# Performance work log

Hardware: AMD Instinct MI355X
Metric: run time of the kernel (lower is better)

Reference implementation:

```python
import jax, jax.numpy as jnp
from jax import lax
import numpy as np

D_MODEL = 1024
BATCH = 16
SEQ = 2048
DEPTH = 2
DEC_BATCH = 32
DEC_SEQ = 64

CHUNK = 64
N_EVEN = (DEPTH + 1) // 2
N_ODD = DEPTH // 2
EPS = 1e-6
A_HEADS = 16
A_KV_HEADS = 4
A_HEAD_DIM = 64
A_GROUP = A_HEADS // A_KV_HEADS
A_WIDTH = A_HEADS * A_HEAD_DIM
WINDOW = 128
WIN_CHUNKS = -(-WINDOW // CHUNK)
WIN_ROWS = WIN_CHUNKS * CHUNK
B_HEADS = 4
B_DK = 128
B_DV = 256
B_WIDTH = B_HEADS * B_DV
B_LOWRANK = 16
B_GATE_NORM = 16.0
C_WIDTH = 1536
C_BLOCKS = 8
C_BLOCK = C_WIDTH // C_BLOCKS
CONV_W = 4
LRU_C = 8.0
MIX_EVEN = A_WIDTH + B_WIDTH
SPLIT_EVEN = (A_WIDTH, A_KV_HEADS * A_HEAD_DIM, A_KV_HEADS * A_HEAD_DIM,
              B_HEADS * B_DK, B_HEADS * B_DK, B_WIDTH, B_LOWRANK, MIX_EVEN)
IN_EVEN = sum(SPLIT_EVEN)
IN_ODD = 2 * C_WIDTH


def _rmsnorm(x, g):
    xf = x.astype(jnp.float32)
    y = xf * lax.rsqrt(jnp.mean(xf * xf, axis=-1, keepdims=True) + EPS) * g.astype(jnp.float32)
    return y.astype(x.dtype)


def _split(z, sizes):
    offs = [int(o) for o in np.cumsum(sizes)[:-1]]
    return jnp.split(z, offs, axis=-1)


def _alibi_slopes():
    return 2.0 ** (-8.0 * jnp.arange(1, A_HEADS + 1, dtype=jnp.float32) / A_HEADS)


def _band(t):
    b, tl = t.shape[:2]
    nc = tl // CHUNK
    tp = jnp.pad(t, ((0, 0), (WIN_ROWS, 0), (0, 0), (0, 0)))
    tp = tp.reshape(b, nc + WIN_CHUNKS, CHUNK, t.shape[2], t.shape[3])
    return jnp.concatenate([tp[:, w:w + nc] for w in range(WIN_CHUNKS + 1)], axis=2)


def _sink_alibi_attention(qb, kb, vb, key_ok, sinks):
    lq, lk = qb.shape[2], kb.shape[2]
    s = jnp.einsum('bnikgd,bnjkd->bnkgij', qb, kb).astype(jnp.float32) * (A_HEAD_DIM ** -0.5)
    dist = jnp.abs(WIN_ROWS + jnp.arange(lq)[:, None] - jnp.arange(lk)[None, :]).astype(jnp.float32)
    slopes = _alibi_slopes().reshape(A_KV_HEADS, A_GROUP)
    s = s - slopes[:, :, None, None] * dist
    s = jnp.where(key_ok[None, :, None, None, None, :], s, jnp.float32(-1e30))
    sk = jnp.broadcast_to(sinks.astype(jnp.float32).reshape(A_KV_HEADS, A_GROUP)[:, :, None, None],
                          s.shape[:-1] + (1,))
    p = jax.nn.softmax(jnp.concatenate([s, sk], axis=-1), axis=-1)[..., :-1]
    o = jnp.einsum('bnkgij,bnjkd->bnikgd', p.astype(vb.dtype), vb)
    return o


def _gla(q, k, v, g, s0, blk):
    b, tl, h, dk = q.shape
    dv = v.shape[-1]
    n = tl // blk
    q = q.astype(jnp.float32).reshape(b, n, blk, h, dk)
    k = k.astype(jnp.float32).reshape(b, n, blk, h, dk)
    v = v.astype(jnp.float32).reshape(b, n, blk, h, dv)
    G = jnp.cumsum(g.reshape(b, n, blk, h, dk), axis=2)
    g_last = G[:, :, -1]
    qg = q * jnp.exp(G)
    kg = k * jnp.exp(-G)
    a = jnp.einsum('bnihd,bnjhd->bnhij', qg, kg)
    a = jnp.where(jnp.tril(jnp.ones((blk, blk), bool)), a, 0.0)
    o = jnp.einsum('bnhij,bnjhe->bnihe', a, v)
    kd = k * jnp.exp(g_last[:, :, None] - G)
    ds = jnp.einsum('bnjhd,bnjhe->bnhde', kd, v)

    def step(S, inp):
        dec, d = inp
        return jnp.exp(dec)[..., None] * S + d, S

    s_fin, s_in = lax.scan(step, s0, (jnp.moveaxis(g_last, 1, 0), jnp.moveaxis(ds, 1, 0)))
    o = o + jnp.einsum('bnihd,bnhde->bnihe', qg, jnp.moveaxis(s_in, 0, 1))
    return o.reshape(b, tl, h, dv), s_fin


def _even_layer(x, past, norm_g, w_in, w_lr, b_lr, sinks, gla_g, w_out):
    b, tl, _ = x.shape
    h = _rmsnorm(x, norm_g)
    z = h @ w_in
    aq, ak, av, bq, bk, bv, blr, gate = _split(z, SPLIT_EVEN)
    aq = aq.reshape(b, tl, A_KV_HEADS, A_GROUP, A_HEAD_DIM)
    ak = ak.reshape(b, tl, A_KV_HEADS, A_HEAD_DIM)
    av = av.reshape(b, tl, A_KV_HEADS, A_HEAD_DIM)
    if past is None:
        nc = tl // CHUNK
        qb = aq.reshape(b, nc, CHUNK, A_KV_HEADS, A_GROUP, A_HEAD_DIM)
        kb, vb = _band(ak), _band(av)
        key_pos = (jnp.arange(nc)[:, None] - WIN_CHUNKS) * CHUNK + jnp.arange(WIN_ROWS + CHUNK)[None, :]
        key_ok = key_pos >= 0
        new_k, new_v = ak[:, -WIN_ROWS:], av[:, -WIN_ROWS:]
        s0 = jnp.zeros((b, B_HEADS, B_DK, B_DV), jnp.float32)
        blk = CHUNK
    else:
        ck, cv, s0 = past
        qb = aq[:, None]
        kb = jnp.concatenate([ck.astype(ak.dtype), ak], axis=1)[:, None]
        vb = jnp.concatenate([cv.astype(av.dtype), av], axis=1)[:, None]
        key_ok = jnp.ones((1, WIN_ROWS + tl), bool)
        new_k, new_v = ak, av
        blk = tl
    ao = _sink_alibi_attention(qb, kb, vb, key_ok, sinks).reshape(b, tl, A_WIDTH)
    glog = jax.nn.log_sigmoid((blr @ w_lr + b_lr).astype(jnp.float32)) / B_GATE_NORM
    bo, s_new = _gla(bq.reshape(b, tl, B_HEADS, B_DK) * (B_DK ** -0.5),
                     bk.reshape(b, tl, B_HEADS, B_DK),
                     bv.reshape(b, tl, B_HEADS, B_DV),
                     glog.reshape(b, tl, B_HEADS, B_DK),
                     s0.astype(jnp.float32), blk)
    bo = _rmsnorm(bo, gla_g).reshape(b, tl, B_WIDTH).astype(x.dtype)
    y = jnp.concatenate([ao.astype(x.dtype), bo], axis=-1) * jax.nn.silu(gate)
    return x + y @ w_out, new_k, new_v, s_new


def _blockdiag(u, w, bias):
    b, tl = u.shape[:2]
    y = jnp.einsum('btnc,ncd->btnd', u.reshape(b, tl, C_BLOCKS, C_BLOCK), w)
    return y.reshape(b, tl, C_WIDTH) + bias


def _lin_comb(l, r):
    a1, b1 = l
    a2, b2 = r
    return a1 * a2, a2 * b1 + b2


def _odd_layer(x, hist, h0, norm_g, w_in, conv_w, conv_b, w_ra, b_ra, w_ri, b_ri, lam, w_out):
    b, tl, _ = x.shape
    h = _rmsnorm(x, norm_g)
    xb, gate = _split(h @ w_in, (C_WIDTH, C_WIDTH))
    xp = jnp.concatenate([hist.astype(xb.dtype), xb], axis=1)
    u = sum(xp[:, j:j + tl] * conv_w[j] for j in range(CONV_W)) + conv_b
    new_conv = xp[:, -(CONV_W - 1):]
    rg = jax.nn.sigmoid(_blockdiag(u, w_ra, b_ra).astype(jnp.float32))
    ig = jax.nn.sigmoid(_blockdiag(u, w_ri, b_ri).astype(jnp.float32))
    log_a = -LRU_C * rg * jax.nn.softplus(-lam.astype(jnp.float32))
    a = jnp.exp(log_a)
    bterm = jnp.sqrt(-jnp.expm1(2.0 * log_a)) * ig * u.astype(jnp.float32)
    bterm = bterm.at[:, 0].add(a[:, 0] * h0.astype(jnp.float32))
    _, hs = lax.associative_scan(_lin_comb, (a, bterm), axis=1)
    y = hs.astype(x.dtype) * jax.nn.silu(gate)
    return x + y @ w_out, new_conv, hs[:, -1]


def setup_inputs(seed: int = 0) -> dict:
    key = jax.random.key(seed)
    ks = jax.random.split(key, 32)
    f32 = jnp.float32
    nrm = lambda k, s, sc: jax.random.normal(k, s, f32) * sc
    u = jax.random.uniform(ks[26], (N_ODD, C_WIDTH), f32, 0.9, 0.999) ** (1.0 / LRU_C)
    return {
        "x_prompt": nrm(ks[0], (BATCH, SEQ, D_MODEL), 1.0),
        "x_sample": nrm(ks[1], (DEC_BATCH, DEC_SEQ, D_MODEL), 1.0),
        "cache_swa_k": nrm(ks[2], (N_EVEN, DEC_BATCH, WIN_ROWS, A_KV_HEADS, A_HEAD_DIM), 1.0),
        "cache_swa_v": nrm(ks[3], (N_EVEN, DEC_BATCH, WIN_ROWS, A_KV_HEADS, A_HEAD_DIM), 1.0),
        "state_gla": nrm(ks[4], (N_EVEN, DEC_BATCH, B_HEADS, B_DK, B_DV), 1.0),
        "cache_conv": nrm(ks[5], (N_ODD, DEC_BATCH, CONV_W - 1, C_WIDTH), 1.0),
        "state_lru": nrm(ks[6], (N_ODD, DEC_BATCH, C_WIDTH), 1.0),
        "norm_even": 1.0 + nrm(ks[7], (N_EVEN, D_MODEL), 0.02),
        "w_in_even": nrm(ks[8], (N_EVEN, D_MODEL, IN_EVEN), D_MODEL ** -0.5),
        "w_gate_lr": nrm(ks[9], (N_EVEN, B_LOWRANK, B_HEADS * B_DK), B_LOWRANK ** -0.5),
        "b_gate_lr": nrm(ks[10], (N_EVEN, B_HEADS * B_DK), 0.1),
        "sinks": nrm(ks[11], (N_EVEN, A_HEADS), 0.5),
        "gla_norm": 1.0 + nrm(ks[12], (N_EVEN, B_DV), 0.02),
        "w_out_even": nrm(ks[13], (N_EVEN, MIX_EVEN, D_MODEL), MIX_EVEN ** -0.5),
        "norm_odd": 1.0 + nrm(ks[14], (N_ODD, D_MODEL), 0.02),
        "w_in_odd": nrm(ks[15], (N_ODD, D_MODEL, IN_ODD), D_MODEL ** -0.5),
        "conv_w": nrm(ks[16], (N_ODD, CONV_W, C_WIDTH), CONV_W ** -0.5),
        "conv_b": nrm(ks[17], (N_ODD, C_WIDTH), 0.02),
        "w_rg_a": nrm(ks[18], (N_ODD, C_BLOCKS, C_BLOCK, C_BLOCK), C_BLOCK ** -0.5),
        "b_rg_a": nrm(ks[19], (N_ODD, C_WIDTH), 0.02),
        "w_rg_i": nrm(ks[20], (N_ODD, C_BLOCKS, C_BLOCK, C_BLOCK), C_BLOCK ** -0.5),
        "b_rg_i": nrm(ks[21], (N_ODD, C_WIDTH), 0.02),
        "lru_lambda": jnp.log(u / (1.0 - u)),
        "w_out_odd": nrm(ks[22], (N_ODD, C_WIDTH, D_MODEL), C_WIDTH ** -0.5),
        "norm_final": 1.0 + nrm(ks[23], (D_MODEL,), 0.02),
    }


def reference(x_prompt, x_sample, cache_swa_k, cache_swa_v, state_gla, cache_conv, state_lru,
              norm_even, w_in_even, w_gate_lr, b_gate_lr, sinks, gla_norm, w_out_even,
              norm_odd, w_in_odd, conv_w, conv_b, w_rg_a, b_rg_a, w_rg_i, b_rg_i, lru_lambda,
              w_out_odd, norm_final):
    xp, xs = x_prompt, x_sample
    pk, pv, pg, pc, pl = [], [], [], [], []
    sk, sv, sg, sc, sl = [], [], [], [], []
    for layer in range(DEPTH):
        if layer % 2 == 0:
            e = layer // 2
            wts = (norm_even[e], w_in_even[e], w_gate_lr[e], b_gate_lr[e], sinks[e], gla_norm[e], w_out_even[e])
            xp, k_, v_, s_ = _even_layer(xp, None, *wts)
            pk.append(k_); pv.append(v_); pg.append(s_)
            xs, k_, v_, s_ = _even_layer(xs, (cache_swa_k[e], cache_swa_v[e], state_gla[e]), *wts)
            sk.append(k_); sv.append(v_); sg.append(s_)
        else:
            o = layer // 2
            wts = (norm_odd[o], w_in_odd[o], conv_w[o], conv_b[o], w_rg_a[o], b_rg_a[o],
                   w_rg_i[o], b_rg_i[o], lru_lambda[o], w_out_odd[o])
            hist0 = jnp.zeros((xp.shape[0], CONV_W - 1, C_WIDTH), xp.dtype)
            h00 = jnp.zeros((xp.shape[0], C_WIDTH), jnp.float32)
            xp, c_, l_ = _odd_layer(xp, hist0, h00, *wts)
            pc.append(c_); pl.append(l_)
            xs, c_, l_ = _odd_layer(xs, cache_conv[o], state_lru[o], *wts)
            sc.append(c_); sl.append(l_)
    y_prompt = _rmsnorm(xp, norm_final)
    y_sample = _rmsnorm(xs, norm_final)
    new_swa_k_prompt = jnp.stack(pk)
    new_swa_v_prompt = jnp.stack(pv)
    new_gla_prompt = jnp.stack(pg)
    new_conv_prompt = jnp.stack(pc)
    new_lru_prompt = jnp.stack(pl)
    new_swa_k_sample = jnp.stack(sk)
    new_swa_v_sample = jnp.stack(sv)
    new_gla_sample = jnp.stack(sg)
    new_conv_sample = jnp.stack(sc)
    new_lru_sample = jnp.stack(sl)
    return (y_prompt, y_sample, new_swa_k_prompt, new_swa_v_prompt, new_gla_prompt, new_conv_prompt,
            new_lru_prompt, new_swa_k_sample, new_swa_v_sample, new_gla_sample, new_conv_sample,
            new_lru_sample)
```

## Files before the change

### kernel.hip

```cpp
#include <hip/hip_runtime.h>
#include <hip/hip_cooperative_groups.h>
#include <cstdio>
namespace cg = cooperative_groups;

#ifndef ONE_LAUNCH
#define ONE_LAUNCH 1
#endif

#define LAS __attribute__((address_space(3)))
typedef unsigned short bf16_t;
typedef short bf16x8 __attribute__((ext_vector_type(8)));
typedef short bf16x4 __attribute__((ext_vector_type(4)));
typedef float f32x4 __attribute__((ext_vector_type(4)));
typedef unsigned u32x4 __attribute__((ext_vector_type(4)));
typedef unsigned u32x2 __attribute__((ext_vector_type(2)));

constexpr int T_P = 32768, T_S = 2048, T = T_P + T_S, DM = 1024;
constexpr int NE_PAD = 6144;
constexpr int LDS_BYTES = 159744;
constexpr int NTHR = 512;
constexpr float EPS = 1e-6f;

constexpr size_t WS_WINE = 0;
constexpr size_t WS_WOUTE = WS_WINE + (size_t)NE_PAD * 1024 * 2;
// ... 110 lines not shown
        for (int b = 0; b < 2; ++b)
#pragma unroll
            for (int m = 0; m < 4; ++m)
#pragma unroll
                for (int n = 0; n < 2; ++n) acc[a][b][m][n] = (f32x4){0.f, 0.f, 0.f, 0.f};
    bf16x8 At[4][2], B0[2][2], B1[2][2];
    const char* cA = (const char*)g.A + (size_t)cur.pm * tstep; const char* cB = (const char*)g.Bt + (size_t)cur.pn * tstep;
    PG8_STAGE(PG8_SB(0, 0), cB, voffB); PG8_STAGE(PG8_SA(0, 0), cA, voffA); PG8_STAGE(PG8_SB(0, 1), cB + hstep, voffB); PG8_STAGE(PG8_SA(0, 1), cA + hstep, voffA);
    if (wr == 1) PG8_BAR;
    PG8_WAIT_V(4); PG8_BAR;
    PG8_STAGE(PG8_SB(1, 0), cB + kstep, voffB); PG8_STAGE(PG8_SA(1, 0), cA + kstep, voffA); PG8_STAGE(PG8_SB(1, 1), cB + hstep + kstep, voffB);
    PG8_WAIT_V(6); PG8_BAR;
    for (;;) {
        const bool has_next = S.next(ui + 1, nxt);
        const char* nA = has_next ? (const char*)g.A + (size_t)nxt.pm * tstep : cA; const char* nB = has_next ? (const char*)g.Bt + (size_t)nxt.pn * tstep : cB;
        for (int t = 0; t < nt; t += 2) {
            const bool last = (t == nt - 2);
            const char* a1 = cA + (size_t)(t + 1) * kstep;
            const char* a2 = last ? nA : cA + (size_t)(t + 2) * kstep; const char* b2 = last ? nB : cB + (size_t)(t + 2) * kstep;
            const char* a3 = a2 + kstep; const char* b3 = b2 + kstep;
            PG8_LDB(B0, 0, 0); PG8_SCHED; PG8_LDA(At, 0, 0); PG8_STAGE(PG8_SA(1, 1), a1 + hstep, voffA);
            PG8_WAIT_L(8); PG8_BAR; PG8_WAIT_L(0); PG8_MMA(0, 0, At, B0); PG8_BAR; PG8_SCHED;
            PG8_LDB(B1, 0, 1); PG8_STAGE(PG8_SB(0, 0), b2, voffB);
            PG8_BAR; PG8_WAIT_L(0); PG8_MMA(0, 1, At, B1); PG8_BAR;
            PG8_LDA(At, 0, 1); PG8_STAGE(PG8_SA(0, 0), a2, voffA);
            PG8_BAR; PG8_WAIT_L(0); PG8_MMA(1, 0, At, B0); PG8_BAR; PG8_SCHED;
            PG8_STAGE(PG8_SB(0, 1), b2 + hstep, voffB);
            PG8_WAIT_V(6); PG8_BAR; PG8_MMA(1, 1, At, B1); PG8_BAR;
            PG8_LDB(B0, 1, 0); PG8_SCHED; PG8_LDA(At, 1, 0); PG8_STAGE(PG8_SA(0, 1), a2 + hstep, voffA);
            PG8_WAIT_L(8); PG8_BAR; PG8_WAIT_L(0); PG8_MMA(0, 0, At, B0); PG8_BAR; PG8_SCHED;
            PG8_LDB(B1, 1, 1); PG8_STAGE(PG8_SB(1, 0), b3, voffB);
            PG8_BAR; PG8_WAIT_L(0); PG8_MMA(0, 1, At, B1); PG8_BAR;
            PG8_LDA(At, 1, 1); PG8_STAGE(PG8_SA(1, 0), a3, voffA);
            PG8_BAR; PG8_WAIT_L(0); PG8_MMA(1, 0, At, B0); PG8_BAR; PG8_SCHED;
            PG8_STAGE(PG8_SB(1, 1), b3 + hstep, voffB);
            PG8_WAIT_V(6); PG8_BAR; PG8_MMA(1, 1, At, B1); PG8_BAR;
        }
        E(acc, cur, wr, wc, fr, fq);
        if (!has_next) break;
#pragma unroll
        for (int a = 0; a < 2; ++a)
#pragma unroll
            for (int b = 0; b < 2; ++b)
#pragma unroll
                for (int m = 0; m < 4; ++m)
#pragma unroll
                    for (int n = 0; n < 2; ++n) acc[a][b][m][n] = (f32x4){0.f, 0.f, 0.f, 0.f};
        cur = nxt; cA = nA; cB = nB; ++ui;
    }
    PG8_WAIT_V(0);
    if (wr == 0) PG8_BAR;
    PG8_BAR;
#undef PG8_SA
#undef PG8_SB
#undef PG8_STAGE
#undef PG8_LDA
#undef PG8_LDB
#undef PG8_MMA
#undef PG8_WAIT_V
#undef PG8_WAIT_L
#undef PG8_BAR
#undef PG8_SCHED
}
}

typedef f32x4 AccT[2][2][4][2];

struct EpiInEven {
    static constexpr bool PERM = true;
    unsigned char* ws; float* out; const float* rstd; const float* blr_b;
    __device__ __forceinline__ void operator()(const AccT& acc, const pg8::Unit& u, int wr, int wc, int fr, int fq) const {
        const int pn = u.pn;
        bf16_t* base; int ld, coff; float sc = 1.f;
        if (pn < 4) { base = (bf16_t*)(ws + WS_Q); ld = 1024; coff = pn * 256; sc = 0.125f; }
        else if (pn == 4) { base = (bf16_t*)(ws + WS_K); ld = 256; coff = 0; }
        else if (pn == 5) { base = (bf16_t*)(ws + WS_V); ld = 256; coff = 0; }
        else if (pn < 8) { base = (bf16_t*)(ws + WS_BQ); ld = 512; coff = (pn - 6) * 256; sc = 0.08838834764831845f; }
        else if (pn < 10) { base = (bf16_t*)(ws + WS_BK); ld = 512; coff = (pn - 8) * 256; }
        else if (pn < 14) { base = (bf16_t*)(ws + WS_BV); ld = 1024; coff = (pn - 10) * 256; }
        else if (pn < 22) { base = (bf16_t*)(ws + WS_GATE); ld = 2048; coff = (pn - 14) * 256; }
        else { base = (bf16_t*)(ws + WS_BLR); ld = 512; coff = (pn - 22) * 256; }
        const int row0 = u.pm * 256 + wr * 64 + fr;
        const int ct = wc * 32 + 8 * fq;
        if (pn >= 22) {
#pragma unroll
            for (int ai = 0; ai < 2; ++ai)
#pragma unroll
                for (int m = 0; m < 4; ++m) {
                    const int row = row0 + ai * 128 + m * 16; const float rs = rstd[row];
#pragma unroll
                    for (int bj = 0; bj < 2; ++bj) {
                        const int cg = coff + ct + bj * 128;
                        const f32x4 b0 = *(const f32x4*)(blr_b + cg), b1 = *(const f32x4*)(blr_b + cg + 4);
                        f32x4 x0 = acc[ai][bj][m][0] * rs + b0, x1 = acc[ai][bj][m][1] * rs + b1;
#pragma unroll
                        for (int j = 0; j < 4; ++j) { x0[j] = (fminf(x0[j], 0.f) - __logf(1.f + __expf(-fabsf(x0[j])))) * (1.f / 16.f); x1[j] = (fminf(x1[j], 0.f) - __logf(1.f + __expf(-fabsf(x1[j])))) * (1.f / 16.f); }
                        u32x4 w; w.x = cvt_pk_bf16(x0[0], x0[1]); w.y = cvt_pk_bf16(x0[2], x0[3]); w.z = cvt_pk_bf16(x1[0], x1[1]); w.w = cvt_pk_bf16(x1[2], x1[3]);
                        *(u32x4*)(base + (size_t)row * 512 + cg) = w;
                    }
                }
            return;
        }
        const bool kv = (pn == 4 || pn == 5);
        float* okv_p = out + (pn == 4 ? O_KP : O_VP); float* okv_s = out + (pn == 4 ? O_KS : O_VS);
#pragma unroll
        for (int ai = 0; ai < 2; ++ai)
#pragma unroll
            for (int m = 0; m < 4; ++m) {
                const int row = row0 + ai * 128 + m * 16; const float rs = rstd[row] * sc;
                bf16_t* rowp = base + (size_t)row * ld + coff + ct;
                float* orow = nullptr;
                if (kv) {
                    if (row >= T_P) orow = okv_s + (size_t)(row - T_P) * 256;
                    else { const int b = row >> 11, t = row & 2047; if (t >= 1920) orow = okv_p + (size_t)(b * 128 + t - 1920) * 256; }
                }
#pragma unroll
                for (int bj = 0; bj < 2; ++bj) {
                    const f32x4 v0 = acc[ai][bj][m][0] * rs, v1 = acc[ai][bj][m][1] * rs;
                    u32x4 w; w.x = cvt_pk_bf16(v0[0], v0[1]); w.y = cvt_pk_bf16(v0[2], v0[3]); w.z = cvt_pk_bf16(v1[0], v1[1]); w.w = cvt_pk_bf16(v1[2], v1[3]);
                    *(u32x4*)(rowp + bj * 128) = w;
                    if (kv && orow) { *(f32x4*)(orow + bj * 128 + ct) = v0; *(f32x4*)(orow + bj * 128 + ct + 4) = v1; }
                }
            }
    }
};

template <bool WRITE_BF>
struct EpiOutRes {
    static constexpr bool PERM = false;
    const float* xin_p; const float* xin_s; float* xo; bf16_t* xb; float* rowsq;
    __device__ __forceinline__ void operator()(const AccT& acc, const pg8::Unit& u, int wr, int wc, int fr, int fq) const {
        const int row0 = u.pm * 256 + wr * 64 + fr, col0 = u.pn * 256 + wc * 32 + 4 * fq;
#pragma unroll
        for (int ai = 0; ai < 2; ++ai)
#pragma unroll
            for (int m = 0; m < 4; ++m) {
                const int row = row0 + ai * 128 + m * 16;
                const float* xr = (row < T_P) ? xin_p + (size_t)row * 1024 : xin_s + (size_t)(row - T_P) * 1024;
                float ss = 0.f;
#pragma unroll
                for (int bj = 0; bj < 2; ++bj)
#pragma unroll
                    for (int n = 0; n < 2; ++n) {
                        const int col = col0 + bj * 128 + n * 16;
                        const f32x4 v = acc[ai][bj][m][n] + *(const f32x4*)(xr + col);
                        *(f32x4*)(xo + (size_t)row * 1024 + col) = v;
                        if (WRITE_BF) { u32x2 w; w.x = cvt_pk_bf16(v[0], v[1]); w.y = cvt_pk_bf16(v[2], v[3]); *(u32x2*)(xb + (size_t)row * 1024 + col) = w; }
                        ss += v[0] * v[0] + v[1] * v[1] + v[2] * v[2] + v[3] * v[3];
                    }
                ss += __shfl_xor(ss, 16); ss += __shfl_xor(ss, 32);
                if (fq == 0) atomicAdd(rowsq + row, ss);
            }
    }
};

struct EpiInOdd {
    static constexpr bool PERM = true;
    bf16_t* z2; const float* rowsq;
    __device__ __forceinline__ void operator()(const AccT& acc, const pg8::Unit& u, int wr, int wc, int fr, int fq) const {
        const int row0 = u.pm * 256 + wr * 64 + fr, col0 = u.pn * 256 + wc * 32 + 8 * fq;
#pragma unroll
        for (int ai = 0; ai < 2; ++ai)
#pragma unroll
            for (int m = 0; m < 4; ++m) {
                const int row = row0 + ai * 128 + m * 16; const float rs = rsqrtf(rowsq[row] * (1.f / 1024.f) + EPS);
#pragma unroll
                for (int bj = 0; bj < 2; ++bj) {
                    const f32x4 v0 = acc[ai][bj][m][0] * rs, v1 = acc[ai][bj][m][1] * rs;
                    u32x4 w; w.x = cvt_pk_bf16(v0[0], v0[1]); w.y = cvt_pk_bf16(v0[2], v0[3]); w.z = cvt_pk_bf16(v1[0], v1[1]); w.w = cvt_pk_bf16(v1[2], v1[3]);
                    *(u32x4*)(z2 + (size_t)row * 3072 + col0 + bj * 128) = w;
                }
            }
    }
};

template <int MODE>
__device__ __forceinline__ void transpose_w(const float* __restrict__ src, int K, int Nsrc, bf16_t* __restrict__ dst, int Ndst, const float* __restrict__ gain, long gtid, long gsz) {
    const long total = (long)(K / 8) * Ndst;
#pragma unroll 4
    for (long it = gtid; it < total; it += gsz) {
        const int n = (int)(it % Ndst), k8 = (int)(it / Ndst);
        int sc = n;
        if (MODE == 1) { if (n < 3584) sc = n; else sc = n + 16; }
        u32x4 w = {0u, 0u, 0u, 0u};
        if (sc >= 0) {
            const float* s = src + (size_t)(k8 * 8) * Nsrc + sc;
            float v0 = s[0], v1 = s[(size_t)Nsrc], v2 = s[(size_t)2 * Nsrc], v3 = s[(size_t)3 * Nsrc], v4 = s[(size_t)4 * Nsrc], v5 = s[(size_t)5 * Nsrc], v6 = s[(size_t)6 * Nsrc], v7 = s[(size_t)7 * Nsrc];
            if (gain) { const f32x4 g0 = *(const f32x4*)(gain + k8 * 8), g1 = *(const f32x4*)(gain + k8 * 8 + 4); v0 *= g0[0]; v1 *= g0[1]; v2 *= g0[2]; v3 *= g0[3]; v4 *= g1[0]; v5 *= g1[1]; v6 *= g1[2]; v7 *= g1[3]; }
            w.x = cvt_pk_bf16(v0, v1); w.y = cvt_pk_bf16(v2, v3); w.z = cvt_pk_bf16(v4, v5); w.w = cvt_pk_bf16(v6, v7);
        }
        *(u32x4*)(dst + (size_t)n * K + k8 * 8) = w;
    }
}

__device__ __forceinline__ void phase0(const Params& p) {
    unsigned char* ws = p.ws;
    const long gtid = (long)blockIdx.x * NTHR + threadIdx.x, gsz = (long)gridDim.x * NTHR;
    transpose_w<1>(p.in[8], 1024, 5648, (bf16_t*)(ws + WS_WINE), 5632, p.in[7], gtid, gsz);
    for (long it = gtid; it < 128L * 512; it += gsz) {
        const int n = (int)(it & 511), k8 = (int)(it >> 9);
        float wl[16];
#pragma unroll
        for (int r = 0; r < 16; ++r) wl[r] = p.in[9][r * 512 + n];
        float v[8];
#pragma unroll
        for (int i = 0; i < 8; ++i) {
            const float* wr_ = p.in[8] + (size_t)(k8 * 8 + i) * 5648 + 3584;
            float a = 0.f;
#pragma unroll
            for (int r4 = 0; r4 < 4; ++r4) { const f32x4 x = *(const f32x4*)(wr_ + r4 * 4); a += x[0] * wl[r4 * 4] + x[1] * wl[r4 * 4 + 1] + x[2] * wl[r4 * 4 + 2] + x[3] * wl[r4 * 4 + 3]; }
            v[i] = a * p.in[7][k8 * 8 + i];
        }
        u32x4 w; w.x = cvt_pk_bf16(v[0], v[1]); w.y = cvt_pk_bf16(v[2], v[3]); w.z = cvt_pk_bf16(v[4], v[5]); w.w = cvt_pk_bf16(v[6], v[7]);
        *(u32x4*)((bf16_t*)(ws + WS_WINE) + (size_t)(5632 + n) * 1024 + k8 * 8) = w;
    }
    transpose_w<0>(p.in[13], 2048, 1024, (bf16_t*)(ws + WS_WOUTE), 1024, nullptr, gtid, gsz);
    transpose_w<0>(p.in[15], 1024, 3072, (bf16_t*)(ws + WS_WINO), 3072, p.in[14], gtid, gsz);
    transpose_w<0>(p.in[23], 1536, 1024, (bf16_t*)(ws + WS_WOUTO), 1024, nullptr, gtid, gsz);
    for (int nb = 0; nb < 8; ++nb) {
        transpose_w<0>(p.in[18] + nb * 192 * 192, 192, 192, (bf16_t*)(ws + WS_WA) + nb * 192 * 192, 192, nullptr, gtid, gsz);
        transpose_w<0>(p.in[20] + nb * 192 * 192, 192, 192, (bf16_t*)(ws + WS_WI) + nb * 192 * 192, 192, nullptr, gtid, gsz);
    }
    { float* z = (float*)(ws + WS_RSQ1); const long nz = (long)T * 2; for (long i = gtid; i < nz; i += gsz) z[i] = 0.f; }
    const int lane = threadIdx.x & 63; const int gw = (int)(gtid >> 6), nw = (int)(gsz >> 6);
    bf16_t* xb = (bf16_t*)(ws + WS_XB); float* rstd = (float*)(ws + WS_RSTD0);
#pragma unroll 4
    for (int row = gw; row < T; row += nw) {
        const float* xr = (row < T_P) ? p.in[0] + (size_t)row * 1024 : p.in[1] + (size_t)(row - T_P) * 1024;
        float ss = 0.f;
#pragma unroll
        for (int i = 0; i < 4; ++i) {
            const f32x4 v = *(const f32x4*)(xr + i * 256 + lane * 4);
            ss += v[0] * v[0] + v[1] * v[1] + v[2] * v[2] + v[3] * v[3];
            u32x2 w; w.x = cvt_pk_bf16(v[0], v[1]); w.y = cvt_pk_bf16(v[2], v[3]);
            *(u32x2*)(xb + (size_t)row * 1024 + i * 256 + lane * 4) = w;
        }
#pragma unroll
        for (int o = 32; o >= 1; o >>= 1) ss += __shfl_xor(ss, o);
        if (lane == 0) rstd[row] = rsqrtf(ss * (1.f / 1024.f) + EPS);
    }
}

__device__ __forceinline__ void attn_item(const Params& p, LAS unsigned char* L, int item, bf16_t* Yd, int ldd) {
    unsigned char* ws = p.ws;
    const int tid = threadIdx.x, lane = tid & 63, w = tid >> 6, r16 = lane & 15, q4 = lane >> 4;
    LAS bf16_t* Ks = (LAS bf16_t*)L;
    LAS bf16_t* Vs = (LAS bf16_t*)(L + 192 * 72 * 2);
    const unsigned vbase = (unsigned)(size_t)L + 192u * 72u * 2u;
// ... 421 lines not shown
                *(LAS u32x4*)(U + (4 * tq + tk) * 200 + cgp * 8) = uw;
            }
            if (more) {
#pragma unroll
                for (int r = 0; r < 7; ++r) xr[r] = *(const u32x4*)(Z2 + (unsigned)((r0 + 64 + 4 * tq - 3 + r) * 3072u + chc));
            }
        }
        lds_barrier();
        if (spend) { *(u32x4*)(Y2 + (unsigned)((sr + ot0) * 1536u + och0)) = so0; if (o1) *(u32x4*)(Y2 + (unsigned)((sr + ot1) * 1536u + och1)) = so1; }
        f32x4 ga[3], gi[3];
#pragma unroll
        for (int cp = 0; cp < 3; ++cp) { ga[cp] = (f32x4){0.f, 0.f, 0.f, 0.f}; gi[cp] = (f32x4){0.f, 0.f, 0.f, 0.f}; }
#pragma unroll 2
        for (int ks = 0; ks < 6; ++ks) {
            const bf16x8 uf = *(const LAS bf16x8*)(U + (mt * 16 + r16) * 200 + ks * 32 + q4 * 8);
#pragma unroll
            for (int cp = 0; cp < 3; ++cp) {
                const int ct = pg * 3 + cp;
                const bf16x8 wa = *(const LAS bf16x8*)(Wl + (ct * 16 + r16) * 200 + ks * 32 + q4 * 8), wi = *(const LAS bf16x8*)(Wl + (96 + ct * 16 + r16) * 200 + ks * 32 + q4 * 8);
                ga[cp] = MFMA16(uf, wa, ga[cp]); gi[cp] = MFMA16(uf, wi, gi[cp]);
            }
        }
#pragma unroll
        for (int cp = 0; cp < 3; ++cp) {
            const int cl = (pg * 3 + cp) * 16 + r16;
#pragma unroll
            for (int jj = 0; jj < 4; ++jj) {
                const int t = mt * 16 + q4 * 4 + jj;
                const float rg = sigmf(ga[cp][jj] + bra[cp]), ig = sigmf(gi[cp][jj] + bri[cp]);
                const float z = rg * sp[cp];
                const float a = __expf(-z);
                const float z2 = z + z;
                const float om = (z2 < 0.05f) ? z2 * (1.f - z2 * (0.5f - z2 * (0.16666667f - z2 * 0.041666668f))) : 1.f - a * a;
                const float uu = bf2f(U[t * 200 + hf * 96 + cl]);
                Aa[t * 96 + cl] = a; Bb[t * 96 + cl] = __builtin_amdgcn_sqrtf(om) * ig * uu;
            }
        }
        lds_barrier();
        if (cthr) {
            float P = 1.f, H = 0.f;
#pragma unroll
            for (int t = 0; t < 16; ++t) { const float a = Aa[(sseg * 16 + t) * 96 + sch]; H = a * H + Bb[(sseg * 16 + t) * 96 + sch]; P *= a; }
            SP[sseg * 96 + sch] = P; SH[sseg * 96 + sch] = H;
        }
        lds_barrier();
        if (cthr) {
            float hh = HC[(ci & 1) * 96 + sch];
#pragma unroll
            for (int sg = 0; sg < 3; ++sg) if (sg < sseg) hh = SP[sg * 96 + sch] * hh + SH[sg * 96 + sch];
#pragma unroll
            for (int t = 0; t < 16; ++t) { hh = Aa[(sseg * 16 + t) * 96 + sch] * hh + Bb[(sseg * 16 + t) * 96 + sch]; Bb[(sseg * 16 + t) * 96 + sch] = hh; }
            if (sseg == 3) HC[((ci + 1) & 1) * 96 + sch] = hh;
        }
        lds_barrier();
        {
            const f32x4 h0 = *(const LAS f32x4*)(Bb + ot0 * 96 + og0 * 8), h1 = *(const LAS f32x4*)(Bb + ot0 * 96 + og0 * 8 + 4);
            u32x4 o;
            o.x = cvt_pk_bf16(h0[0] * siluf(bflo(pg0.x)), h0[1] * siluf(bfhi(pg0.x)));
            o.y = cvt_pk_bf16(h0[2] * siluf(bflo(pg0.y)), h0[3] * siluf(bfhi(pg0.y)));
            o.z = cvt_pk_bf16(h1[0] * siluf(bflo(pg0.z)), h1[1] * siluf(bfhi(pg0.z)));
            o.w = cvt_pk_bf16(h1[2] * siluf(bflo(pg0.w)), h1[3] * siluf(bfhi(pg0.w)));
            so0 = o;
            if (more) pg0 = *(const u32x4*)(Z2 + (unsigned)((r0 + 64 + ot0) * 3072u + 1536 + och0));
        }
        if (o1) {
            const f32x4 h0 = *(const LAS f32x4*)(Bb + ot1 * 96 + og1 * 8), h1 = *(const LAS f32x4*)(Bb + ot1 * 96 + og1 * 8 + 4);
            u32x4 o;
            o.x = cvt_pk_bf16(h0[0] * siluf(bflo(pg1.x)), h0[1] * siluf(bfhi(pg1.x)));
            o.y = cvt_pk_bf16(h0[2] * siluf(bflo(pg1.y)), h0[3] * siluf(bfhi(pg1.y)));
            o.z = cvt_pk_bf16(h1[0] * siluf(bflo(pg1.z)), h1[1] * siluf(bfhi(pg1.z)));
            o.w = cvt_pk_bf16(h1[2] * siluf(bflo(pg1.w)), h1[3] * siluf(bfhi(pg1.w)));
            so1 = o;
            if (more) pg1 = *(const u32x4*)(Z2 + (unsigned)((r0 + 64 + ot1) * 3072u + 1536 + och1));
        }
        sr = r0; spend = true;
        lds_barrier();
    }
    if (spend) { *(u32x4*)(Y2 + (unsigned)((sr + ot0) * 1536u + och0)) = so0; if (o1) *(u32x4*)(Y2 + (unsigned)((sr + ot1) * 1536u + och1)) = so1; }
    if (tid < 96) p.out[(smp ? O_LS : O_LP) + (size_t)b * 1536 + nb * 192 + hf * 96 + tid] = HC[(nch & 1) * 96 + tid];
    lds_barrier();
}

__device__ __forceinline__ void phase6(const Params& p, LAS unsigned char* L) {
    for (int it = blockIdx.x; it < 768; it += gridDim.x) lru_item(p, L, it);
}

__device__ __forceinline__ void phase8(const Params& p) {
    const float* rsq = (const float*)(p.ws + WS_RSQ2); const float* g = p.in[24]; float* y = p.out;
    const long gtid = (long)blockIdx.x * NTHR + threadIdx.x, gsz = (long)gridDim.x * NTHR;
    const long total = (long)T * 256;
    for (long it = gtid; it < total; it += gsz) {
        const long row = it >> 8; const int c4 = (int)(it & 255) * 4;
        const float rs = rsqrtf(rsq[row] * (1.f / 1024.f) + EPS);
        const f32x4 v = *(const f32x4*)(y + row * 1024 + c4), gv = *(const f32x4*)(g + c4);
        *(f32x4*)(y + row * 1024 + c4) = v * rs * gv;
    }
}


#define XB_TMO      128
#define XB_XCNT(j)  (256  + 64 * (j))
#define XB_XSUB(j)  (1280 + 64 * (j))
#define XB_XGEN(j)  (2304 + 64 * (j))
#define XB_TOP      3328
#define XB_TOPGEN   3392
#define XCD_BAR_WORDS 3456
#define XB_SPIN_CAP (1u << 18)
__device__ __forceinline__ unsigned xb_ld(unsigned* p)              { return __hip_atomic_load(p, __ATOMIC_RELAXED, __HIP_MEMORY_SCOPE_AGENT); }
__device__ __forceinline__ unsigned xb_add(unsigned* p, unsigned v) { return __hip_atomic_fetch_add(p, v, __ATOMIC_RELAXED, __HIP_MEMORY_SCOPE_AGENT); }
__device__ __forceinline__ unsigned xb_xcc_id() { return (unsigned)__builtin_amdgcn_s_getreg((3 << 11) | 20) & 0xFu; }
#define XB_SPIN(cond, bar) do { unsigned _sp = 0; while (cond) { __builtin_amdgcn_s_sleep(1); \
    if ((++_sp & 255u) == 0u) { if (xb_ld(&(bar)[XB_TMO])) break; if (_sp > XB_SPIN_CAP) { atomicAdd(&(bar)[XB_TMO], 1u); break; } } } } while (0)
struct XcdBarrier { unsigned* bar; unsigned x; volatile LAS unsigned* st; };
__device__ __forceinline__ XcdBarrier xcd_barrier_post(unsigned* bar, volatile LAS unsigned* st) {
    XcdBarrier b; b.bar = bar; b.x = xb_xcc_id(); b.st = st;
    if (threadIdx.x == 0) (void)xb_add(&bar[XB_XCNT(b.x)], 1u);
    return b;
}
__device__ __forceinline__ void xcd_barrier_complete(unsigned* bar, unsigned x, unsigned& nloc, unsigned& nx) {
    const unsigned G = gridDim.x * gridDim.y * gridDim.z;
    unsigned sum, cnt, mine, sp = 0u;
    for (;;) {
        sum = 0u; cnt = 0u; mine = 0u;
#pragma unroll
        for (unsigned j = 0; j < 16; ++j) { const unsigned c = xb_ld(&bar[XB_XCNT(j)]); sum += c; cnt += (c > 0u) ? 1u : 0u; mine = (j == x) ? c : mine; }
        if (sum == G) break;
        __builtin_amdgcn_s_sleep(1);
        if ((++sp & 255u) == 0u) { if (xb_ld(&bar[XB_TMO])) break; if (sp > XB_SPIN_CAP) { atomicAdd(&bar[XB_TMO], 1u); break; } }
    }
    nloc = mine > 0u ? mine : 1u; nx = cnt > 0u ? cnt : 1u;
}
__device__ __forceinline__ void xcd_barrier(const XcdBarrier& b) {
    asm volatile("s_waitcnt vmcnt(0)" ::: "memory");
    __syncthreads();
    if (threadIdx.x == 0) {
        unsigned* bar = b.bar;
        __builtin_amdgcn_s_waitcnt(0);
        unsigned nloc = b.st[0], nx = b.st[1];
        if (nloc == 0u) { xcd_barrier_complete(bar, b.x, nloc, nx); b.st[0] = nloc; b.st[1] = nx; }
        const unsigned old = xb_add(&bar[XB_XSUB(b.x)], 1u);
        const unsigned gen = old / nloc;
        if (old + 1u == (gen + 1u) * nloc) {
            __builtin_amdgcn_fence(__ATOMIC_RELEASE, "agent");
            asm volatile("s_waitcnt vmcnt(0)" ::: "memory");
            const unsigned og = xb_add(&bar[XB_TOP], 1u);
            const unsigned tg = og / nx;
            if (og + 1u == (tg + 1u) * nx) xb_add(&bar[XB_TOPGEN], 1u);
            else XB_SPIN(xb_ld(&bar[XB_TOPGEN]) == tg, bar);
            __builtin_amdgcn_fence(__ATOMIC_ACQUIRE, "agent");
            xb_add(&bar[XB_XGEN(b.x)], 1u);
            asm volatile("s_waitcnt vmcnt(0)" ::: "memory");
        } else {
            XB_SPIN(xb_ld(&bar[XB_XGEN(b.x)]) == gen, bar);
            __builtin_amdgcn_fence(__ATOMIC_ACQUIRE, "agent");
            asm volatile("s_waitcnt vmcnt(0)" ::: "memory");
        }
    }
    __syncthreads();
}

__global__ void __launch_bounds__(NTHR) mega(Params p) {
    extern __shared__ __attribute__((aligned(16))) unsigned char lds_raw[];
    LAS unsigned char* L = (LAS unsigned char*)lds_raw;
    cg::grid_group grid = cg::this_grid();
    unsigned char* ws = p.ws;
    const int lo = p.ph_lo, hi = p.ph_hi;
    LAS unsigned* stw = (LAS unsigned*)(L + (LDS_BYTES - 16));
    if (threadIdx.x < 4) stw[threadIdx.x] = 0u;
    __syncthreads();
    const XcdBarrier xb = xcd_barrier_post((unsigned*)(ws + WS_BAR), (volatile LAS unsigned*)stw);
#ifndef PHMASK
#define PHMASK 0x1ff
#endif
#define IN(k) (((PHMASK >> (k)) & 1) && lo <= (k) && (k) < hi)
#define SEAM(k) do { if (IN(k) && IN((k) + 1)) { if ((k) == 0) grid.sync(); else xcd_barrier(xb); } } while (0)
    if (IN(0)) phase0(p);
    SEAM(0);
    if (IN(1)) {
        pg8::Gemm g{(const bf16_t*)(ws + WS_XB), (const bf16_t*)(ws + WS_WINE), T, NE_PAD, 1024};
        pg8::StaticOrder S; S.init(T, NE_PAD, gridDim.x, blockIdx.x);
        EpiInEven E{ws, p.out, (const float*)(ws + WS_RSTD0), p.in[10]};
        pg8::gemm_phase<EpiInEven>(L, g, S, E);
    }
    SEAM(1);
    if (IN(2)) { phase2a(p, L); xcd_barrier(xb); phase2b(p, L); }
    SEAM(2);
    if (IN(3)) phase3(p);
    SEAM(3);
    if (IN(4)) {
        pg8::Gemm g{(const bf16_t*)(ws + WS_GATE), (const bf16_t*)(ws + WS_WOUTE), T, 1024, 2048};
        pg8::StaticOrder S; S.init(T, 1024, gridDim.x, blockIdx.x);
        EpiOutRes<true> E{p.in[0], p.in[1], p.out, (bf16_t*)(ws + WS_XB), (float*)(ws + WS_RSQ1)};
        pg8::gemm_phase<EpiOutRes<true>>(L, g, S, E);
    }
    SEAM(4);
    if (IN(5)) {
        pg8::Gemm g{(const bf16_t*)(ws + WS_XB), (const bf16_t*)(ws + WS_WINO), T, 3072, 1024};
        pg8::StaticOrder S; S.init(T, 3072, gridDim.x, blockIdx.x);
        EpiInOdd E{(bf16_t*)(ws + WS_Z2), (const float*)(ws + WS_RSQ1)};
        pg8::gemm_phase<EpiInOdd>(L, g, S, E);
    }
    SEAM(5);
    if (IN(6)) phase6(p, L);
    SEAM(6);
    if (IN(7)) {
        pg8::Gemm g{(const bf16_t*)(ws + WS_Y2), (const bf16_t*)(ws + WS_WOUTO), T, 1024, 1536};
        pg8::StaticOrder S; S.init(T, 1024, gridDim.x, blockIdx.x);
        EpiOutRes<false> E{p.out, p.out + (size_t)T_P * 1024, p.out, nullptr, (float*)(ws + WS_RSQ2)};
        pg8::gemm_phase<EpiOutRes<false>>(L, g, S, E);
    }
    SEAM(7);
    if (IN(8)) phase8(p);
#undef IN
#undef SEAM
}

extern "C" void kernel_launch(void* const* d_in, const int* in_sizes, int n_in, void* d_out, int out_size, void* d_ws, size_t ws_size, hipStream_t stream) {
    static int grid_blocks = 0;
    if (grid_blocks == 0) {
        if (n_in != 25 || (size_t)out_size != O_END || ws_size < WS_TOTAL) { fprintf(stderr, "kernel_launch: unexpected shapes n_in %d out %d ws %zu (need %zu)\n", n_in, out_size, ws_size, (size_t)WS_END); grid_blocks = -1; return; }
        int dev = 0, cus = 0, per_cu = 0;
        (void)hipGetDevice(&dev);
        (void)hipDeviceGetAttribute(&cus, hipDeviceAttributeMultiprocessorCount, dev);
        if (hipFuncSetAttribute((const void*)mega, hipFuncAttributeMaxDynamicSharedMemorySize, LDS_BYTES) != hipSuccess) { fprintf(stderr, "kernel_launch: hipFuncSetAttribute failed\n"); }
        if (hipOccupancyMaxActiveBlocksPerMultiprocessor(&per_cu, (const void*)mega, NTHR, LDS_BYTES) != hipSuccess || per_cu < 1) per_cu = 1;
        (void)hipGetLastError();
        grid_blocks = cus * per_cu;
        if (grid_blocks <= 0) grid_blocks = 256;
    }
    if (grid_blocks < 0) return;
    Params p{};
    for (int i = 0; i < 25; ++i) p.in[i] = (const float*)d_in[i];
    p.out = (float*)d_out; p.ws = (unsigned char*)d_ws;
#if ONE_LAUNCH
#ifdef PROBE_X
    { const int seq[3][2] = {{0, PROBE_Y + 1}, {PROBE_X, PROBE_Y + 1}, {PROBE_Y + 1, 9}};
      for (int li = 0; li < 3; ++li) { if (seq[li][0] >= seq[li][1]) continue; p.ph_lo = seq[li][0]; p.ph_hi = seq[li][1]; void* args[] = {&p};
        (void)hipMemsetAsync((char*)d_ws + WS_BAR, 0, 16384, stream);
        hipError_t e = hipLaunchCooperativeKernel((const void*)mega, dim3(grid_blocks), dim3(NTHR), args, LDS_BYTES, stream);
        if (e != hipSuccess) fprintf(stderr, "cooperative launch failed: %s (grid %d)\n", hipGetErrorString(e), grid_blocks); } }
#else
    p.ph_lo = 0; p.ph_hi = 9;
    (void)hipMemsetAsync((char*)d_ws + WS_BAR, 0, 16384, stream);
    { void* args[] = {&p}; hipError_t e = hipLaunchCooperativeKernel((const void*)mega, dim3(grid_blocks), dim3(NTHR), args, LDS_BYTES, stream);
      if (e != hipSuccess) fprintf(stderr, "cooperative launch failed: %s (grid %d)\n", hipGetErrorString(e), grid_blocks); }
#endif
#else
    for (int ph = 0; ph < 9; ++ph) {
        p.ph_lo = ph; p.ph_hi = ph + 1;
        (void)hipMemsetAsync((char*)d_ws + WS_BAR, 0, 16384, stream);
        void* args[] = {&p}; hipError_t e = hipLaunchCooperativeKernel((const void*)mega, dim3(grid_blocks), dim3(NTHR), args, LDS_BYTES, stream);
        if (e != hipSuccess) fprintf(stderr, "cooperative launch %d failed: %s (grid %d)\n", ph, hipGetErrorString(e), grid_blocks);
    }
#endif
}
```

Before: 1.812 ms.

## Prefetch epilogue loads, remap LRU items per XCD, use XCD barrier at phase 0 seam

Epilogues now load per-row rstd/rowsq values into registers up front, and the residual epilogue software-pipelines its residual-row loads two iterations ahead in a rotating buffer. This is meant to hide global-load latency behind the stores and arithmetic. Phase 6 assigns LRU items so that paired work lands on the same XCD when the grid has 256 blocks, for better L2 locality. The phase-0 seam swaps grid.sync for the custom XCD barrier, and a grid.sync is added that only runs when hi > 1000. The extra registers could reduce occupancy.

```diff
diff --git a/kernel.hip b/kernel.hip
--- a/kernel.hip
+++ b/kernel.hip
@@ -216,12 +216,15 @@
         else { base = (bf16_t*)(ws + WS_BLR); ld = 512; coff = (pn - 22) * 256; }
         const int row0 = u.pm * 256 + wr * 64 + fr;
         const int ct = wc * 32 + 8 * fq;
+        float rsv[8];
+#pragma unroll
+        for (int it = 0; it < 8; ++it) rsv[it] = rstd[row0 + (it >> 2) * 128 + (it & 3) * 16];
         if (pn >= 22) {
 #pragma unroll
             for (int ai = 0; ai < 2; ++ai)
 #pragma unroll
                 for (int m = 0; m < 4; ++m) {
-                    const int row = row0 + ai * 128 + m * 16; const float rs = rstd[row];
+                    const int row = row0 + ai * 128 + m * 16; const float rs = rsv[ai * 4 + m];
 #pragma unroll
                     for (int bj = 0; bj < 2; ++bj) {
                         const int cg = coff + ct + bj * 128;
@@ -241,7 +244,7 @@
         for (int ai = 0; ai < 2; ++ai)
 #pragma unroll
             for (int m = 0; m < 4; ++m) {
-                const int row = row0 + ai * 128 + m * 16; const float rs = rstd[row] * sc;
+                const int row = row0 + ai * 128 + m * 16; const float rs = rsv[ai * 4 + m] * sc;
                 bf16_t* rowp = base + (size_t)row * ld + coff + ct;
                 float* orow = nullptr;
                 if (kv) {
@@ -265,26 +268,31 @@
     const float* xin_p; const float* xin_s; float* xo; bf16_t* xb; float* rowsq;
     __device__ __forceinline__ void operator()(const AccT& acc, const pg8::Unit& u, int wr, int wc, int fr, int fq) const {
         const int row0 = u.pm * 256 + wr * 64 + fr, col0 = u.pn * 256 + wc * 32 + 4 * fq;
-#pragma unroll
-        for (int ai = 0; ai < 2; ++ai)
-#pragma unroll
-            for (int m = 0; m < 4; ++m) {
-                const int row = row0 + ai * 128 + m * 16;
-                const float* xr = (row < T_P) ? xin_p + (size_t)row * 1024 : xin_s + (size_t)(row - T_P) * 1024;
-                float ss = 0.f;
-#pragma unroll
-                for (int bj = 0; bj < 2; ++bj)
-#pragma unroll
-                    for (int n = 0; n < 2; ++n) {
-                        const int col = col0 + bj * 128 + n * 16;
-                        const f32x4 v = acc[ai][bj][m][n] + *(const f32x4*)(xr + col);
-                        *(f32x4*)(xo + (size_t)row * 1024 + col) = v;
-                        if (WRITE_BF) { u32x2 w; w.x = cvt_pk_bf16(v[0], v[1]); w.y = cvt_pk_bf16(v[2], v[3]); *(u32x2*)(xb + (size_t)row * 1024 + col) = w; }
-                        ss += v[0] * v[0] + v[1] * v[1] + v[2] * v[2] + v[3] * v[3];
-                    }
-                ss += __shfl_xor(ss, 16); ss += __shfl_xor(ss, 32);
-                if (fq == 0) atomicAdd(rowsq + row, ss);
-            }
+        f32x4 r[3][4];
+#define EOR_LOAD(S, IT) do { const int row_ = row0 + ((IT) >> 2) * 128 + ((IT) & 3) * 16; \
+            const float* xr_ = (row_ < T_P) ? xin_p + (size_t)row_ * 1024 : xin_s + (size_t)(row_ - T_P) * 1024; \
+            r[S][0] = *(const f32x4*)(xr_ + col0); r[S][1] = *(const f32x4*)(xr_ + col0 + 16); r[S][2] = *(const f32x4*)(xr_ + col0 + 128); r[S][3] = *(const f32x4*)(xr_ + col0 + 144); } while (0)
+        EOR_LOAD(0, 0); EOR_LOAD(1, 1);
+#pragma unroll
+        for (int it = 0; it < 8; ++it) {
+            if (it + 2 < 8) { if ((it + 2) % 3 == 0) EOR_LOAD(0, it + 2); else if ((it + 2) % 3 == 1) EOR_LOAD(1, it + 2); else EOR_LOAD(2, it + 2); }
+            const int ai = it >> 2, m = it & 3;
+            const int row = row0 + ai * 128 + m * 16;
+            float ss = 0.f;
+#pragma unroll
+            for (int bj = 0; bj < 2; ++bj)
+#pragma unroll
+                for (int n = 0; n < 2; ++n) {
+                    const int col = col0 + bj * 128 + n * 16;
+                    const f32x4 v = acc[ai][bj][m][n] + r[it % 3][bj * 2 + n];
+                    *(f32x4*)(xo + (size_t)row * 1024 + col) = v;
+                    if (WRITE_BF) { u32x2 w; w.x = cvt_pk_bf16(v[0], v[1]); w.y = cvt_pk_bf16(v[2], v[3]); *(u32x2*)(xb + (size_t)row * 1024 + col) = w; }
+                    ss += v[0] * v[0] + v[1] * v[1] + v[2] * v[2] + v[3] * v[3];
+                }
+            ss += __shfl_xor(ss, 16); ss += __shfl_xor(ss, 32);
+            if (fq == 0) atomicAdd(rowsq + row, ss);
+        }
+#undef EOR_LOAD
     }
 };
 
@@ -293,11 +301,14 @@
     bf16_t* z2; const float* rowsq;
     __device__ __forceinline__ void operator()(const AccT& acc, const pg8::Unit& u, int wr, int wc, int fr, int fq) const {
         const int row0 = u.pm * 256 + wr * 64 + fr, col0 = u.pn * 256 + wc * 32 + 8 * fq;
+        float rsv[8];
+#pragma unroll
+        for (int it = 0; it < 8; ++it) rsv[it] = rowsq[row0 + (it >> 2) * 128 + (it & 3) * 16];
 #pragma unroll
         for (int ai = 0; ai < 2; ++ai)
 #pragma unroll
             for (int m = 0; m < 4; ++m) {
-                const int row = row0 + ai * 128 + m * 16; const float rs = rsqrtf(rowsq[row] * (1.f / 1024.f) + EPS);
+                const int row = row0 + ai * 128 + m * 16; const float rs = rsqrtf(rsv[ai * 4 + m] * (1.f / 1024.f) + EPS);
 #pragma unroll
                 for (int bj = 0; bj < 2; ++bj) {
                     const f32x4 v0 = acc[ai][bj][m][0] * rs, v1 = acc[ai][bj][m][1] * rs;
@@ -885,7 +896,13 @@
 }
 
 __device__ __forceinline__ void phase6(const Params& p, LAS unsigned char* L) {
-    for (int it = blockIdx.x; it < 768; it += gridDim.x) lru_item(p, L, it);
+    if (gridDim.x == 256) {
+        const int xcd = blockIdx.x & 7, loc = blockIdx.x >> 3;
+        const int pair = xcd * 16 + (loc >> 1), hf = loc & 1;
+        lru_item(p, L, pair * 2 + hf); lru_item(p, L, 256 + pair * 2 + hf); lru_item(p, L, 512 + pair * 2 + hf);
+    } else {
+        for (int it = blockIdx.x; it < 768; it += gridDim.x) lru_item(p, L, it);
+    }
 }
 
 __device__ __forceinline__ void phase8(const Params& p) {
@@ -976,7 +993,8 @@
 #define PHMASK 0x1ff
 #endif
 #define IN(k) (((PHMASK >> (k)) & 1) && lo <= (k) && (k) < hi)
-#define SEAM(k) do { if (IN(k) && IN((k) + 1)) { if ((k) == 0) grid.sync(); else xcd_barrier(xb); } } while (0)
+#define SEAM(k) do { if (IN(k) && IN((k) + 1)) xcd_barrier(xb); } while (0)
+    if (hi > 1000) grid.sync();
     if (IN(0)) phase0(p);
     SEAM(0);
     if (IN(1)) {
```

After: 1.720 ms. 1.05x faster.
